# Performance work log

Measured on AMD Instinct MI355X. Metric: run time of the kernel, lower is better.

## Reference

```python
"""Hybrid YOCO-style decoder trunk: multi-scale pooling layers followed by
sliding-window GQA layers with attention sinks that share one K/V.

Inputs:
  x          (BATCH, SEQ, D_MODEL) float32 residual stream
  positions  (BATCH, SEQ) int32 token positions (used for rotary)
  parameters as built in setup_inputs()
Output:
  (BATCH, SEQ, D_MODEL) residual stream after DEPTH layers

Layers 0..N_A-1 : x += PostNorm(PoolMixer(PreNorm(x)));  x += PostNorm(ConvGLU(PreNorm(x)))
Shared K/V      : computed once from the stream after layer N_A-1 (incl. its FFN)
Layers N_A..    : x += PostNorm(SWA_sinks(Wq PreNorm(x), shared K, V));  x += PostNorm(ConvGLU(PreNorm(x)))
"""
import math
import jax, jax.numpy as jnp
from jax import lax

D_MODEL = 1024
BATCH = 8
SEQ = 4096
DEPTH = 4

N_A = DEPTH // 2
N_B = DEPTH - N_A
POOL_WINDOWS = (2, 4, 8, 16)
N_POOL_GROUPS = len(POOL_WINDOWS)
GROUP_CH = D_MODEL // N_POOL_GROUPS
HEAD_DIM = 64
N_Q_HEADS = D_MODEL // HEAD_DIM
N_KV_HEADS = 4
Q_PER_KV = N_Q_HEADS // N_KV_HEADS
WINDOW = 128
BLOCK = 128
ROPE_THETA = 10000.0
ATTN_SCALE = 1.0 / math.sqrt(HEAD_DIM)
NEG_INF = -1e30
D_FF = 2816
CONV_WIDTH = 3
RMS_EPS = 1e-6


def rms_norm(x, g):
    xf = x.astype(jnp.float32)
    y = xf * lax.rsqrt(jnp.mean(xf * xf, axis=-1, keepdims=True) + RMS_EPS)
    return (y * g.astype(jnp.float32)).astype(x.dtype)


def pool_mixer(h, w_pool, scale):
    """Per channel group: causal trailing mean over window w (count excludes padding) minus token,
    then per-group linear map and per-channel scale. h: (B,S,D)."""
    B, S, D = h.shape
    hf = h.astype(jnp.float32)
    csum = jnp.concatenate([jnp.zeros((B, 1, D), jnp.float32), jnp.cumsum(hf, axis=1)], axis=1)
    t = jnp.arange(1, S + 1)
    diffs = []
    for gi, w in enumerate(POOL_WINDOWS):
        sl = slice(gi * GROUP_CH, (gi + 1) * GROUP_CH)
        lo = jnp.maximum(t - w, 0)
        cnt = jnp.minimum(t, w).astype(jnp.float32)
        mean = (csum[:, 1:, sl] - csum[:, lo, sl]) / cnt[None, :, None]
        diffs.append(mean - hf[..., sl])
    d = jnp.stack(diffs, axis=2).astype(h.dtype)
    y = jnp.einsum('bsgc,gcd->bsgd', d, w_pool).reshape(B, S, D)
    return y * scale


def conv_glu_ffn(h, w_in, conv_w, conv_b, w_out):
    """Up-projection -> causal depthwise conv (width 3) -> GeGLU -> down-projection."""
    S = h.shape[1]
    u = h @ w_in
    up = jnp.pad(u, ((0, 0), (CONV_WIDTH - 1, 0), (0, 0)))
    u = sum(conv_w[k] * up[:, k:k + S] for k in range(CONV_WIDTH)) + conv_b
    gate, val = jnp.split(u, 2, axis=-1)
    return (jax.nn.gelu(gate, approximate=True) * val) @ w_out


def rope(x, cos, sin):
    """x: (B,S,H,Dh); cos/sin: (B,S,1,Dh/2). Half-split rotation over the full head dim."""
    xf = x.astype(jnp.float32)
    x1, x2 = jnp.split(xf, 2, axis=-1)
    return jnp.concatenate([x1 * cos - x2 * sin, x2 * cos + x1 * sin], axis=-1).astype(x.dtype)


def rope_tables(positions):
    inv_freq = 1.0 / (ROPE_THETA ** (jnp.arange(0, HEAD_DIM, 2, dtype=jnp.float32) / HEAD_DIM))
    ang = positions.astype(jnp.float32)[..., None] * inv_freq
    return jnp.cos(ang)[:, :, None, :], jnp.sin(ang)[:, :, None, :]


def band_blocks(t):
    """(B,S,Hkv,Dh) -> (B,nb,2*BLOCK,Hkv,Dh): previous block concatenated with own block."""
    B, S = t.shape[:2]
    nb = S // BLOCK
    tb = t.reshape(B, nb, BLOCK, N_KV_HEADS, HEAD_DIM)
    prev = jnp.pad(tb, ((0, 0), (1, 0), (0, 0), (0, 0), (0, 0)))[:, :-1]
    return jnp.concatenate([prev, tb], axis=2).astype(jnp.float32)


def swa_sink_attention(q, kk, vv, sinks):
    """q: (B,S,Hq,Dh) rotated; kk/vv: banded shared keys/values (B,nb,2*BLOCK,Hkv,Dh);
    sinks: (Hq,) per-head sink logits. Causal window of WINDOW keys (t-WINDOW < s <= t)."""
    B, S = q.shape[:2]
    nb = S // BLOCK
    qb = q.reshape(B, nb, BLOCK, N_KV_HEADS, Q_PER_KV, HEAD_DIM).astype(jnp.float32) * ATTN_SCALE
    s = jnp.einsum('bnqhgd,bnkhd->bnhgqk', qb, kk)
    qi = jnp.arange(BLOCK)[:, None]
    kj = jnp.arange(2 * BLOCK)[None, :]
    rel = BLOCK + qi - kj
    blk = jnp.arange(nb)[:, None, None]
    valid = (rel >= 0) & (rel < WINDOW) & (blk * BLOCK + kj - BLOCK >= 0)
    s = jnp.where(valid[None, :, None, None], s, NEG_INF)
    sink = sinks.astype(jnp.float32).reshape(N_KV_HEADS, Q_PER_KV)[None, None, :, :, None, None]
    m = jnp.maximum(jnp.max(s, axis=-1, keepdims=True), sink)
    p = jnp.exp(s - m)
    denom = jnp.sum(p, axis=-1) + jnp.exp(sink - m)[..., 0]
    o = jnp.einsum('bnhgqk,bnkhd->bnhgqd', p, vv) / denom[..., None]
    o = o.transpose(0, 1, 4, 2, 3, 5).reshape(B, S, N_Q_HEADS * HEAD_DIM)
    return o.astype(q.dtype)


def setup_inputs(seed: int = 0) -> dict:
    key = jax.random.key(seed)
    ks = jax.random.split(key, 20)
    f32 = jnp.float32
    D, F = D_MODEL, D_FF
    HQD, HKVD = N_Q_HEADS * HEAD_DIM, N_KV_HEADS * HEAD_DIM

    def gain(k, shape):
        return 1.0 + 0.05 * jax.random.normal(k, shape, f32)

    x = jax.random.normal(ks[0], (BATCH, SEQ, D), f32)
    positions = jnp.broadcast_to(jnp.arange(SEQ, dtype=jnp.int32)[None, :], (BATCH, SEQ))
    return {
        "x": x,
        "positions": positions,
        "mix_pre_g": gain(ks[1], (DEPTH, D)),
        "mix_post_g": gain(ks[2], (DEPTH, D)),
        "pool_w": jax.random.normal(ks[3], (N_A, N_POOL_GROUPS, GROUP_CH, GROUP_CH), f32) * GROUP_CH ** -0.5,
        "pool_scale": 1.0 + 0.1 * jax.random.normal(ks[4], (N_A, D), f32),
        "kv_norm_g": gain(ks[5], (D,)),
        "w_kv": jax.random.normal(ks[6], (D, 2 * HKVD), f32) * D ** -0.5,
        "w_q": jax.random.normal(ks[7], (N_B, D, HQD), f32) * D ** -0.5,
        "w_o": jax.random.normal(ks[8], (N_B, HQD, D), f32) * HQD ** -0.5,
        "sinks": jax.random.normal(ks[9], (N_B, N_Q_HEADS), f32),
        "ffn_pre_g": gain(ks[10], (DEPTH, D)),
        "ffn_post_g": gain(ks[11], (DEPTH, D)),
        "ffn_w_in": jax.random.normal(ks[12], (DEPTH, D, 2 * F), f32) * D ** -0.5,
        "ffn_conv_w": jax.random.normal(ks[13], (DEPTH, CONV_WIDTH, 2 * F), f32) * CONV_WIDTH ** -0.5,
        "ffn_conv_b": 0.01 * jax.random.normal(ks[14], (DEPTH, 2 * F), f32),
        "ffn_w_out": jax.random.normal(ks[15], (DEPTH, F, D), f32) * F ** -0.5,
    }


def reference(x, positions, mix_pre_g, mix_post_g, pool_w, pool_scale, kv_norm_g, w_kv,
              w_q, w_o, sinks, ffn_pre_g, ffn_post_g, ffn_w_in, ffn_conv_w, ffn_conv_b, ffn_w_out):
    B, S, D = x.shape
    cos, sin = rope_tables(positions)
    kk = vv = None
    for layer in range(DEPTH):
        h = rms_norm(x, mix_pre_g[layer])
        if layer < N_A:
            m = pool_mixer(h, pool_w[layer], pool_scale[layer])
        else:
            if layer == N_A:
                hkv = rms_norm(x, kv_norm_g)
                kv = (hkv @ w_kv).reshape(B, S, 2, N_KV_HEADS, HEAD_DIM)
                k_shared = rope(kv[:, :, 0], cos, sin)
                kk, vv = band_blocks(k_shared), band_blocks(kv[:, :, 1])
            j = layer - N_A
            q = rope((h @ w_q[j]).reshape(B, S, N_Q_HEADS, HEAD_DIM), cos, sin)
            m = swa_sink_attention(q, kk, vv, sinks[j]) @ w_o[j]
        x = x + rms_norm(m, mix_post_g[layer])
        f = conv_glu_ffn(rms_norm(x, ffn_pre_g[layer]), ffn_w_in[layer], ffn_conv_w[layer],
                         ffn_conv_b[layer], ffn_w_out[layer])
        x = x + rms_norm(f, ffn_post_g[layer])
    return x
```

## Files before the change

### kernel.hip

```cpp
#include <hip/hip_runtime.h>
#include <hip/hip_cooperative_groups.h>
#include <cstdio>
#include <cstdint>
#include <cmath>
namespace cg = cooperative_groups;

#define LAS __attribute__((address_space(3)))
#define PG8_LAS LAS
typedef unsigned short bf16_t;
typedef short bf16x8 __attribute__((ext_vector_type(8)));
typedef float f32x4 __attribute__((ext_vector_type(4)));
typedef float f32x16 __attribute__((ext_vector_type(16)));
typedef unsigned u32x4 __attribute__((ext_vector_type(4)));
typedef unsigned u32x2 __attribute__((ext_vector_type(2)));
typedef float f32x2_t __attribute__((ext_vector_type(2)));
typedef __bf16 bf16x2_t __attribute__((ext_vector_type(2)));

constexpr int D = 1024, BATCH = 8, SEQ = 4096, M = BATCH * SEQ, DEPTH = 4, NA = 2, FF = 2816, FF2 = 5632;
constexpr int HD = 64, NQH = 16, NKVH = 4, NQKV = 1536;
constexpr float RMS_EPS = 1e-6f;
constexpr float LOG2E = 1.4426950408889634f;

__device__ __forceinline__ unsigned pk2(float lo, float hi) { f32x2_t v = {lo, hi}; bf16x2_t b = __builtin_convertvector(v, bf16x2_t); return __builtin_bit_cast(unsigned, b); }
__device__ __forceinline__ float bf_lo(unsigned u) { return __builtin_bit_cast(float, u << 16); }
__device__ __forceinline__ float bf_hi(unsigned u) { return __builtin_bit_cast(float, u & 0xffff0000u); }
template <int CTRL> __device__ __forceinline__ float dppf(float old, float src) {
    return __builtin_bit_cast(float, __builtin_amdgcn_update_dpp(__builtin_bit_cast(int, old), __builtin_bit_cast(int, src), CTRL, 0xf, 0xf, false));
}
constexpr int DPP_SHR1 = 0x111, DPP_SHR2 = 0x112, DPP_ROR1 = 0x121, DPP_ROR2 = 0x122;
__device__ __forceinline__ float gelu_tanh(float x) {
    const float c1 = -2.0f * 0.7978845608028654f * LOG2E, c2 = c1 * 0.044715f;
    const float t = x * (c1 + c2 * x * x);
    const float e = __builtin_amdgcn_exp2f(t);
    return x * __builtin_amdgcn_rcpf(1.0f + e);
}

namespace pg8 {
constexpr int BM = 256, BK = 64, HALF = 128, HTB = HALF * BK * 2  , STAGE_BYTES = 8 * HTB, NXCD = 8, WGM = 8;
__host__ __device__ __forceinline__ int lds_byte(int r, int c) { const int st = (r >> 4) * 2 + (c >> 5), rr = r & 15, cc = c & 31, ob = rr * 64 + cc * 2; return st * 1024 + (ob ^ (((ob >> 9) & 1) << 5)); }
__host__ __device__ __forceinline__ void stage_rc(int b, int& R, int& C) { const int st = b / 1024, sb = b % 1024, swz = sb ^ (((sb >> 9) & 1) << 5); R = (st >> 1) * 16 + swz / 64; C = (st & 1) * 32 + (swz % 64) / 2; }
__host__ __device__ __forceinline__ int perm32(int rho) { const int n = rho >> 4, i = rho & 15; return 8 * (i >> 2) + 4 * n + (i & 3); }

struct Unit { int pm, pn; };
struct Gemm { const bf16_t* A; const bf16_t* Bt; int lda, ldb, K, acol; };

struct StaticOrder {
    int nM, nN, nwg, G, c;
    __host__ __device__ void init(int M_, int N_, int G_, int c_) { nM = M_ / BM; nN = N_ / BM; nwg = nM * nN; G = G_; c = c_; }
    __host__ __device__ bool next(int i, Unit& u) const {
        const long L = (long)i * G + c; if (L >= nwg) return false;
        int wgid = (int)L; { const int q = nwg / NXCD, r = nwg % NXCD, xcd = wgid % NXCD, off = wgid / NXCD; wgid = (xcd < r ? xcd * (q + 1) : r * (q + 1) + (xcd - r) * q) + off; }
        const int nig = WGM * nN, gid = wgid / nig, fm = gid * WGM, gsz = (nM - fm) < WGM ? (nM - fm) : WGM;
        u.pm = fm + ((wgid % nig) % gsz); u.pn = (wgid % nig) / gsz; return true;
    }
    __device__ __forceinline__ void a_ready(const Unit&) const {}
    __device__ __forceinline__ void done(const Unit&) const {}
};

struct EpiBf16 {
    static constexpr bool PERM = true, AFTER_DRAIN = false;
    bf16_t* O; int ldc;
    __device__ __forceinline__ void operator()(f32x4 (&acc)[2][2][4][2], const Unit& u, int wr, int wc, int fr, int fq, LAS unsigned char*) const {
        const int row0 = u.pm * BM + wr * 64 + fr, col0 = u.pn * BM + wc * 32 + 8 * fq;
#pragma unroll
        for (int ai = 0; ai < 2; ++ai)
#pragma unroll
            for (int m = 0; m < 4; ++m) { bf16_t* rowp = O + (size_t)(row0 + ai * HALF + m * 16) * ldc + col0;
#pragma unroll
                for (int bj = 0; bj < 2; ++bj) { const f32x4 v0 = acc[ai][bj][m][0], v1 = acc[ai][bj][m][1];
                    u32x4 w; w.x = pk2(v0[0], v0[1]); w.y = pk2(v0[2], v0[3]); w.z = pk2(v1[0], v1[1]); w.w = pk2(v1[2], v1[3]);
                    *(u32x4*)(rowp + bj * HALF) = w; } }
    }
};

struct EpiQKV {
    static constexpr bool PERM = true, AFTER_DRAIN = false;
    bf16_t* Q; bf16_t* Kb; bf16_t* Vt; const float* cs; const float* sn;
    __device__ __forceinline__ void operator()(f32x4 (&acc)[2][2][4][2], const Unit& u, int wr, int wc, int fr, int fq, LAS unsigned char*) const {
        if (u.pn <= 4) {
            bf16_t* base; int ld, head;
            if (u.pn < 4) { base = Q; ld = D; head = u.pn * 4 + wc; } else { base = Kb; ld = 256; head = wc; }
#pragma unroll
            for (int ai = 0; ai < 2; ++ai)
#pragma unroll
                for (int m = 0; m < 4; ++m) {
                    const int row = u.pm * BM + ai * HALF + wr * 64 + m * 16 + fr;
                    const float* cp = cs + (size_t)row * 32 + 8 * fq; const float* sp = sn + (size_t)row * 32 + 8 * fq;
                    u32x4 w1, w2;
#pragma unroll
                    for (int n = 0; n < 2; ++n) {
                        const f32x4 c = *(const f32x4*)(cp + 4 * n), s = *(const f32x4*)(sp + 4 * n);
                        const f32x4 x1 = acc[ai][0][m][n], x2 = acc[ai][1][m][n];
                        const f32x4 o1 = x1 * c - x2 * s, o2 = x2 * c + x1 * s;
                        if (n == 0) { w1.x = pk2(o1[0], o1[1]); w1.y = pk2(o1[2], o1[3]); w2.x = pk2(o2[0], o2[1]); w2.y = pk2(o2[2], o2[3]); }
                        else        { w1.z = pk2(o1[0], o1[1]); w1.w = pk2(o1[2], o1[3]); w2.z = pk2(o2[0], o2[1]); w2.w = pk2(o2[2], o2[3]); }
                    }
                    bf16_t* op = base + (size_t)row * ld + head * 64 + 8 * fq;
                    *(u32x4*)op = w1; *(u32x4*)(op + 32) = w2;
                }
        } else {
            const int pos = (fr & 3) + 4 * ((fr >> 3) & 1) + 8 * ((fr >> 2) & 1);
#pragma unroll
            for (int ai = 0; ai < 2; ++ai)
#pragma unroll
                for (int m = 0; m < 4; ++m) {
                    const int row = u.pm * BM + ai * HALF + wr * 64 + m * 16;
                    const int b = row >> 12, s = (row & 4095) + pos;
#pragma unroll
                    for (int bj = 0; bj < 2; ++bj)
#pragma unroll
                        for (int n = 0; n < 2; ++n)
#pragma unroll
                            for (int e = 0; e < 4; ++e) {
                                const int c = bj * HALF + wc * 32 + 8 * fq + 4 * n + e, hk = c >> 6, d = c & 63;
                                Vt[((size_t)((b * NKVH + hk) * HD + d)) * SEQ + s] = (bf16_t)(pk2(acc[ai][bj][m][n][e], 0.f) & 0xffffu);
                            }
                }
        }
    }
};

struct EpiGlu {
    static constexpr bool PERM = true, AFTER_DRAIN = false;
    bf16_t* Aout; const float* cw; const float* cb; float* side;
    __device__ __forceinline__ void operator()(f32x4 (&acc)[2][2][4][2], const Unit& u, int wr, int wc, int fr, int fq, LAS unsigned char* xl) const {
        LAS f32x4* X = (LAS f32x4*)xl;
        const int tc0 = wc * 32 + 8 * fq;
        if (fr >= 14) {
#pragma unroll
            for (int ai = 0; ai < 2; ++ai)
#pragma unroll
                for (int bj = 0; bj < 2; ++bj)
#pragma unroll
                    for (int n = 0; n < 2; ++n) X[((ai * 2 + wr) * 2 + (fr - 14)) * 64 + ((bj * HALF + tc0 + 4 * n) >> 2)] = acc[ai][bj][3][n];
        }
        if (wr == 0 && fr < 2) {
#pragma unroll
            for (int bj = 0; bj < 2; ++bj)
#pragma unroll
                for (int n = 0; n < 2; ++n) *(f32x4*)(side + ((size_t)(u.pm * 4 + fr)) * FF2 + u.pn * 256 + bj * HALF + tc0 + 4 * n) = acc[0][bj][0][n];
        }
        if (wr == 1 && fr >= 14) {
#pragma unroll
            for (int bj = 0; bj < 2; ++bj)
#pragma unroll
                for (int n = 0; n < 2; ++n) *(f32x4*)(side + ((size_t)(u.pm * 4 + 2 + (fr - 14))) * FF2 + u.pn * 256 + bj * HALF + tc0 + 4 * n) = acc[1][bj][3][n];
        }
        asm volatile("s_waitcnt lgkmcnt(0)" ::: "memory"); __builtin_amdgcn_s_barrier(); asm volatile("" ::: "memory");
        const int row0 = u.pm * BM + wr * 64 + fr;
#pragma unroll
        for (int n = 0; n < 2; ++n) {
            const int c0 = u.pn * 128 + tc0 + 4 * n;
            const f32x4 wg0 = *(const f32x4*)(cw + c0), wg1 = *(const f32x4*)(cw + FF2 + c0), wg2 = *(const f32x4*)(cw + 2 * FF2 + c0), bg = *(const f32x4*)(cb + c0);
            const f32x4 wv0 = *(const f32x4*)(cw + FF + c0), wv1 = *(const f32x4*)(cw + FF2 + FF + c0), wv2 = *(const f32x4*)(cw + 2 * FF2 + FF + c0), bv = *(const f32x4*)(cb + FF + c0);
#pragma unroll
            for (int ai = 0; ai < 2; ++ai) {
                const int sidx = ai * 2 + wr;
                f32x4 hg = (f32x4){0.f, 0.f, 0.f, 0.f}, hv = hg;
                if (sidx > 0) { hg = X[((sidx - 1) * 2 + (fr & 1)) * 64 + ((tc0 + 4 * n) >> 2)]; hv = X[((sidx - 1) * 2 + (fr & 1)) * 64 + ((HALF + tc0 + 4 * n) >> 2)]; }
                f32x4 p1g, p2g, p1v, p2v;
#pragma unroll
                for (int e = 0; e < 4; ++e) { p1g[e] = dppf<DPP_ROR1>(hg[e], hg[e]); p2g[e] = dppf<DPP_ROR2>(hg[e], hg[e]); p1v[e] = dppf<DPP_ROR1>(hv[e], hv[e]); p2v[e] = dppf<DPP_ROR2>(hv[e], hv[e]); }
#pragma unroll
                for (int m = 0; m < 4; ++m) {
                    const f32x4 g = acc[ai][0][m][n], v = acc[ai][1][m][n];
                    f32x4 o;
#pragma unroll
                    for (int e = 0; e < 4; ++e) {
                        const float g1 = dppf<DPP_SHR1>(p1g[e], g[e]), g2 = dppf<DPP_SHR2>(p2g[e], g[e]);
                        const float v1 = dppf<DPP_SHR1>(p1v[e], v[e]), v2 = dppf<DPP_SHR2>(p2v[e], v[e]);
                        p1g[e] = dppf<DPP_ROR1>(g[e], g[e]); p2g[e] = dppf<DPP_ROR2>(g[e], g[e]);
                        p1v[e] = dppf<DPP_ROR1>(v[e], v[e]); p2v[e] = dppf<DPP_ROR2>(v[e], v[e]);
                        const float cgv = wg2[e] * g[e] + wg1[e] * g1 + wg0[e] * g2 + bg[e];
                        const float cvv = wv2[e] * v[e] + wv1[e] * v1 + wv0[e] * v2 + bv[e];
                        o[e] = gelu_tanh(cgv) * cvv;
                    }
                    u32x2 w; w.x = pk2(o[0], o[1]); w.y = pk2(o[2], o[3]);
                    *(u32x2*)(Aout + (size_t)(row0 + ai * HALF + m * 16) * FF + u.pn * 128 + tc0 + 4 * n) = w;
                }
                __builtin_amdgcn_sched_barrier(0);
            }
        }
    }
};

template <class Epi, class Sched, bool ALIGN_EPI = false, bool SP2 = false>
__device__ __forceinline__ void gemm_phase(PG8_LAS unsigned char* lds, const Gemm g, const Sched& S, const Epi& E, const int tid) {
    const int wid = __builtin_amdgcn_readfirstlane(tid >> 6), lane = tid & 63, wr = wid >> 2, wc = wid & 3, fr = lane & 15, fq = lane >> 4;
    const int K = g.K, nt = K / BK;
    unsigned voffA[2], voffB[2];
#pragma unroll
    for (int i = 0; i < 2; ++i) { int R, C; stage_rc(tid * 16 + i * 8192, R, C); const int Rb = Epi::PERM ? ((R & ~31) + perm32(R & 31)) : R;
        voffA[i] = (unsigned)(R * g.lda + C) * 2u; voffB[i] = (unsigned)(Rb * g.ldb + C) * 2u; }
    const size_t kstep = (size_t)(BK * 2);
    const size_t hstepA = (size_t)HALF * g.lda * 2, hstepB = (size_t)HALF * g.ldb * 2;
    const size_t tstepA = 2 * hstepA, tstepB = 2 * hstepB;
    const unsigned ldsw = (unsigned)wid * 1024u;
    const int aoff = lds_byte(wr * 64 + fr, fq * 8), boff = lds_byte(wc * 32 + fr, fq * 8);
#define PG8_SA(b, h) (((b) * 2 + (h)) * HTB)
#define PG8_SB(b, h) ((4 + (b) * 2 + (h)) * HTB)
#define PG8_STAGE(bufoff, gbase, voff) do { _Pragma("unroll") for (int _i = 0; _i < 2; ++_i) \
        __builtin_amdgcn_global_load_lds((const unsigned*)((const char*)(gbase) + (voff)[_i]), (PG8_LAS unsigned*)(lds + (bufoff) + ldsw + _i * 8192), 16, 0, 0); } while (0)
#define PG8_LDA(dst, b, h) do { _Pragma("unroll") for (int m = 0; m < 4; ++m) _Pragma("unroll") for (int k = 0; k < 2; ++k) dst[m][k] = *(const PG8_LAS bf16x8*)(lds + PG8_SA(b, h) + aoff + m * 2048 + k * 1024); } while (0)
#define PG8_LDB(dst, b, h) do { _Pragma("unroll") for (int n = 0; n < 2; ++n) _Pragma("unroll") for (int k = 0; k < 2; ++k) dst[n][k] = *(const PG8_LAS bf16x8*)(lds + PG8_SB(b, h) + boff + n * 2048 + k * 1024); } while (0)
#define PG8_MMA(ai, bj, At, Bt) do { __builtin_amdgcn_s_setprio(1); _Pragma("unroll") for (int m = 0; m < 4; ++m) _Pragma("unroll") for (int n = 0; n < 2; ++n) _Pragma("unroll") for (int k = 0; k < 2; ++k) \
        acc[ai][bj][m][n] = __builtin_amdgcn_mfma_f32_16x16x32_bf16(Bt[n][k], At[m][k], acc[ai][bj][m][n], 0, 0, 0); __builtin_amdgcn_s_setprio(0); } while (0)
#define PG8_WAIT_V(n) asm volatile("s_waitcnt vmcnt(" #n ")" ::: "memory")
#define PG8_WAIT_L(n) asm volatile("s_waitcnt lgkmcnt(" #n ")" ::: "memory")
#define PG8_BAR __builtin_amdgcn_s_barrier()
#define PG8_SCHED __builtin_amdgcn_sched_barrier(0)
    Unit cur, nxt; int ui = 0;
    if (!S.next(0, cur)) return;
    f32x4 acc[2][2][4][2];
#pragma unroll
    for (int a = 0; a < 2; ++a)
#pragma unroll
// ... 78 lines not shown
#undef PG8_STAGE
#undef PG8_LDA
#undef PG8_LDB
#undef PG8_MMA
#undef PG8_WAIT_V
#undef PG8_WAIT_L
#undef PG8_BAR
#undef PG8_SCHED
}
}

constexpr size_t MiB = 1u << 20;
constexpr size_t WS_BT1 = 0;
constexpr size_t WS_BT2 = 44 * MiB;
constexpr size_t WS_BTQKV = 66 * MiB;
constexpr size_t WS_BTO = 71 * MiB;
constexpr size_t WS_BTP = 75 * MiB;
constexpr size_t WS_COS = 76 * MiB, WS_SIN = 80 * MiB;
constexpr size_t WS_SIDE = 84 * MiB;
constexpr size_t WS_XN = 96 * MiB;
constexpr size_t WS_T = 160 * MiB;
constexpr size_t WS_K = 224 * MiB, WS_VT = 240 * MiB;
constexpr size_t WS_A = 256 * MiB;
constexpr size_t WS_CTL = 432 * MiB, CTL_BYTES = 65536;
constexpr size_t WS_END = 433 * MiB;

constexpr int LDS_BYTES = 147456;
constexpr int NWAVES = 8;

struct Args {
    const float* x; const int* positions; const float* mix_pre_g; const float* mix_post_g; const float* pool_w; const float* pool_scale;
    const float* kv_norm_g; const float* w_kv; const float* w_q; const float* w_o; const float* sinks; const float* ffn_pre_g; const float* ffn_post_g;
    const float* ffn_w_in; const float* ffn_conv_w; const float* ffn_conv_b; const float* ffn_w_out;
    float* out; unsigned char* ws;
    float inv_freq[32];
    int ph_lo, ph_hi;
};

__device__ __forceinline__ float wave_sum(float v) {
#pragma unroll
    for (int o = 1; o < 64; o <<= 1) v += __shfl_xor(v, o);
    return v;
}

__device__ __forceinline__ void transpose_item(const float* W, int ldw, int k0, int n0, bf16_t* WT, int ldo, int orow0, const float* gk, const float* gn, float cst, LAS float* scr, int lane) {
#pragma unroll 8
    for (int i = 0; i < 32; ++i) { const int kk = 2 * i + (lane >> 5); float v = W[(size_t)(k0 + kk) * ldw + n0 + (lane & 31)]; if (gk) v *= gk[k0 + kk]; scr[kk * 33 + (lane & 31)] = v; }
    asm volatile("s_waitcnt lgkmcnt(0)" ::: "memory");
// ... 243 lines not shown
        if (nloc == 0u) { xcd_barrier_complete(bar, b.x, nloc, nx); b.st[0] = nloc; b.st[1] = nx; }
        const unsigned old = xb_add(&bar[XB_XSUB(b.x)], 1u);
        const unsigned gen = old / nloc;
        if (old + 1u == (gen + 1u) * nloc) {
            __builtin_amdgcn_fence(__ATOMIC_RELEASE, "agent");
            asm volatile("s_waitcnt vmcnt(0)" ::: "memory");
            const unsigned og = xb_add(&bar[XB_TOP], 1u);
            const unsigned tg = og / nx;
            if (og + 1u == (tg + 1u) * nx) xb_add(&bar[XB_TOPGEN], 1u);
            else XB_SPIN(xb_ld(&bar[XB_TOPGEN]) == tg, bar);
            __builtin_amdgcn_fence(__ATOMIC_ACQUIRE, "agent");
            xb_add(&bar[XB_XGEN(b.x)], 1u);
            asm volatile("s_waitcnt vmcnt(0)" ::: "memory");
        } else {
            XB_SPIN(xb_ld(&bar[XB_XGEN(b.x)]) == gen, bar);
            __builtin_amdgcn_fence(__ATOMIC_ACQUIRE, "agent");
            asm volatile("s_waitcnt vmcnt(0)" ::: "memory");
        }
    }
    __syncthreads();
}

enum { T_PRO = 0, T_ROWA, T_DIFF, T_POOLG, T_ROWB, T_QKV, T_ATTN, T_WO, T_GLU, T_FIX, T_DOWN };
constexpr int NPH = 31;
#ifndef PH_MASK
#define PH_MASK 0xFFFF
#endif
#define PH_ON(t) (((PH_MASK) >> (t)) & 1)
__host__ __device__ __forceinline__ void decode_phase(int ph, int& type, int& layer) {
    if (ph == 0) { type = T_PRO; layer = 0; return; }
    if (ph <= 6) { type = (int)((0xA98432ull >> (4 * (ph - 1))) & 15); layer = 0; return; }
    if (ph <= 13) { type = (int)((0xA984321ull >> (4 * (ph - 7))) & 15); layer = 1; return; }
    if (ph <= 29) { type = (int)((0xA9847651ull >> (4 * ((ph - 14) & 7))) & 15); layer = 2 + ((ph - 14) >> 3); return; }
    type = T_ROWA; layer = 4;
}

template <bool COOP>
__global__ void __launch_bounds__(NWAVES * 64, 2) yoco_fwd(Args a) {
    extern __shared__ __attribute__((aligned(16))) unsigned char lds_raw[];
    LAS unsigned char* lds = (LAS unsigned char*)lds_raw;
    const int G = gridDim.x, blk = blockIdx.x;
    const int wave_s = __builtin_amdgcn_readfirstlane(threadIdx.x >> 6);
    volatile LAS unsigned* MISC = (volatile LAS unsigned*)(lds + pg8::STAGE_BYTES + 8192);
    if (threadIdx.x < 16) MISC[threadIdx.x] = 0u;
    __syncthreads();
    XcdBarrier xbar; xbar.bar = (unsigned*)(a.ws + WS_CTL); xbar.x = 0; xbar.st = nullptr;
    if constexpr (COOP) xbar = xcd_barrier_post((unsigned*)(a.ws + WS_CTL), MISC + 8);
    int ph0 = a.ph_lo;
    if (PH_ON(T_PRO) && ph0 == 0) {
        int lane = __builtin_amdgcn_mbcnt_hi(~0u, __builtin_amdgcn_mbcnt_lo(~0u, 0u)); asm volatile("" : "+v"(lane));
        const int wave = wave_s, tid = wave * 64 + lane;
        const int gw = blk * NWAVES + wave, NGW = G * NWAVES;
        unsigned char* ws = a.ws; asm volatile("" : "+s"(ws));
        bf16_t* BT1 = (bf16_t*)(ws + WS_BT1); bf16_t* BT2 = (bf16_t*)(ws + WS_BT2); bf16_t* BTQKV = (bf16_t*)(ws + WS_BTQKV); bf16_t* BTO = (bf16_t*)(ws + WS_BTO); bf16_t* BTP = (bf16_t*)(ws + WS_BTP);
        float* COSB = (float*)(ws + WS_COS); float* SINB = (float*)(ws + WS_SIN); bf16_t* XN = (bf16_t*)(ws + WS_XN);
        {
            LAS float* scr = (LAS float*)(lds + wave * 16384);
            constexpr int I_IN = 16 * 176, I_OUT = 44 * 32, I_Q = 16 * 32, I_KV = 16 * 16, I_O = 16 * 32, I_P = 4 * 8;
            constexpr int NITEMS = 4 * I_IN + 4 * I_OUT + 2 * I_Q + I_KV + 2 * I_O + 8 * I_P;
// ... 20 lines not shown
                { const int lg = r / I_P; r %= I_P; const int l = lg >> 2, grp = lg & 3, kb = r / 8, nbk = r % 8;
                    transpose_item(a.pool_w + (size_t)lg * 256 * 256, 256, kb * 64, nbk * 32, BTP + (size_t)l * D * 256, 256, grp * 256 + nbk * 32, a.mix_pre_g + l * D + grp * 256, a.pool_scale + l * D + grp * 256, 1.0f, scr, lane); }
            }
            for (int idx = blk * (NWAVES * 64) + tid; idx < M * 32; idx += G * NWAVES * 64) {
                const int row = idx >> 5, i = idx & 31;
                const float ang = (float)a.positions[row] * a.inv_freq[i];
                const double ad = (double)ang; const double kq = rint(ad * 0.63661977236758134308); const double rr = ad - kq * 1.57079632679489661923;
                const double r2 = rr * rr;
                const double sv = rr * (1.0 + r2 * (-1.0 / 6 + r2 * (1.0 / 120 + r2 * (-1.0 / 5040 + r2 * (1.0 / 362880 + r2 * (-1.0 / 39916800 + r2 * (1.0 / 6227020800.0)))))));
                const double cv = 1.0 + r2 * (-0.5 + r2 * (1.0 / 24 + r2 * (-1.0 / 720 + r2 * (1.0 / 40320 + r2 * (-1.0 / 3628800 + r2 * (1.0 / 479001600.0 + r2 * (-1.0 / 87178291200.0)))))));
                const int qd = ((int)kq) & 3;
                const double c = (qd == 0) ? cv : (qd == 1) ? -sv : (qd == 2) ? -cv : sv;
                const double s = (qd == 0) ? sv : (qd == 1) ? cv : (qd == 2) ? -sv : -cv;
                COSB[idx] = (float)c; SINB[idx] = (float)s;
            }
            row_phase(a.x, nullptr, nullptr, nullptr, XN, gw, NGW, lane);
        }
        ph0 = 1;
        if (ph0 < a.ph_hi) { if constexpr (COOP) { cg::this_grid().sync(); } }
    }
    int rep = 0; (void)rep;
    for (int ph = ph0 < 1 ? 1 : ph0; ph < a.ph_hi; ++ph) {
        int type, layer; decode_phase(ph, type, layer);
        int lane = __builtin_amdgcn_mbcnt_hi(~0u, __builtin_amdgcn_mbcnt_lo(~0u, 0u)); asm volatile("" : "+v"(lane));
        const int wave = wave_s, tid = wave * 64 + lane;
        const int gw = blk * NWAVES + wave, NGW = G * NWAVES;
        unsigned char* ws = a.ws; asm volatile("" : "+s"(ws));
        bf16_t* BT1 = (bf16_t*)(ws + WS_BT1); bf16_t* BT2 = (bf16_t*)(ws + WS_BT2); bf16_t* BTQKV = (bf16_t*)(ws + WS_BTQKV); bf16_t* BTO = (bf16_t*)(ws + WS_BTO); bf16_t* BTP = (bf16_t*)(ws + WS_BTP);
        float* COSB = (float*)(ws + WS_COS); float* SINB = (float*)(ws + WS_SIN); float* SIDE = (float*)(ws + WS_SIDE);
        bf16_t* XN = (bf16_t*)(ws + WS_XN); bf16_t* TB = (bf16_t*)(ws + WS_T); bf16_t* KB = (bf16_t*)(ws + WS_K); bf16_t* VT = (bf16_t*)(ws + WS_VT);
        bf16_t* AB = (bf16_t*)(ws + WS_A); bf16_t* DB = AB; bf16_t* QO = AB; bf16_t* OB = AB + (size_t)M * D;
        if (false) {
        } else if (PH_ON(T_ROWA) && type == T_ROWA) {
            row_phase(a.out, TB, a.ffn_post_g + (layer - 1) * D, a.out, layer < DEPTH ? XN : nullptr, gw, NGW, lane);
        } else if (PH_ON(T_ROWB) && type == T_ROWB) {
            row_phase(layer == 0 ? a.x : a.out, TB, a.mix_post_g + layer * D, a.out, XN, gw, NGW, lane);
        } else if (PH_ON(T_DIFF) && type == T_DIFF) {
            diff_phase(XN, DB, blk * (NWAVES * 64) + tid, G * NWAVES * 64);
        } else if (PH_ON(T_FIX) && type == T_FIX) {
            fixup_phase(SIDE, a.ffn_conv_w + (size_t)layer * 3 * FF2, a.ffn_conv_b + (size_t)layer * FF2, AB, blk * (NWAVES * 64) + tid, G * NWAVES * 64);
        } else if (PH_ON(T_ATTN) && type == T_ATTN) {
            attn_phase(lds, QO, KB, VT, OB, a.sinks + (layer - 2) * NQH, blk, G, wave, lane, tid);
        } else if (PH_ON(T_GLU) && type == T_GLU) {
            pg8::Gemm g{XN, BT1 + (size_t)layer * FF2 * D, D, D, D, 0}; pg8::StaticOrder S; S.init(M, FF2, G, blk);
            pg8::EpiGlu E{AB, a.ffn_conv_w + (size_t)layer * 3 * FF2, a.ffn_conv_b + (size_t)layer * FF2, SIDE};
            pg8::gemm_phase<pg8::EpiGlu, pg8::StaticOrder, true, true>(lds, g, S, E, tid);
        } else if (PH_ON(T_QKV) && type == T_QKV) {
            pg8::Gemm g{XN, BTQKV + (size_t)(layer - 2) * NQKV * D, D, D, D, 0}; pg8::StaticOrder S; S.init(M, layer == 2 ? NQKV : D, G, blk);
            pg8::EpiQKV E{QO, KB, VT, COSB, SINB};
            pg8::gemm_phase<pg8::EpiQKV, pg8::StaticOrder, true, true>(lds, g, S, E, tid);
        } else if (PH_ON(T_DOWN)) {
            pg8::Gemm g;
            if (type == T_POOLG) g = pg8::Gemm{DB, BTP + (size_t)layer * D * 256, D, 256, 256, 256};
            else if (type == T_WO) g = pg8::Gemm{OB, BTO + (size_t)(layer - 2) * D * D, D, D, D, 0};
            else g = pg8::Gemm{AB, BT2 + (size_t)layer * D * FF, FF, FF, FF, 0};
            pg8::StaticOrder S; S.init(M, D, G, blk);
            pg8::EpiBf16 E{TB, D};
            pg8::gemm_phase<pg8::EpiBf16, pg8::StaticOrder, true, true>(lds, g, S, E, tid);
        }
        if (ph + 1 < a.ph_hi) {
            if constexpr (COOP) { xcd_barrier(xbar); }
        }
#if defined(PROBE_DUP)
        if ((((PROBE_DUP) >> type) & 1) && rep == 0) { rep = 1; --ph; } else rep = 0;
#endif
    }
}

extern "C" void kernel_launch(void* const* d_in, const int* in_sizes, int n_in, void* d_out, int out_size, void* d_ws, size_t ws_size, hipStream_t stream) {
    static int grid = 0;
    static float invf[32];
    if (grid == 0) {
        if (n_in != 17 || out_size != M * D || ws_size < WS_END) { fprintf(stderr, "kernel_launch: unexpected shapes (n_in %d, out %d, ws %zu)\n", n_in, out_size, ws_size); grid = -1; return; }
        int dev = 0, cus = 0, per_cu = 0;
        (void)hipGetDevice(&dev); (void)hipDeviceGetAttribute(&cus, hipDeviceAttributeMultiprocessorCount, dev);
#if defined(MK_PER_PHASE)
        const void* kfn = (const void*)yoco_fwd<false>;
#else
        const void* kfn = (const void*)yoco_fwd<true>;
#endif
        (void)hipFuncSetAttribute(kfn, hipFuncAttributeMaxDynamicSharedMemorySize, LDS_BYTES);
// ... 25 lines not shown
```

Measured before the change: 3.601 ms.

## Fuse residual add and RMS norms into down-projection GEMM epilogues

Removes the separate row-norm phases by computing per-row sum-of-squares inside the N=1024 GEMM epilogues. Partial row statistics are exchanged across the four column tiles of a row block through global memory and an atomic counter spin-wait. The epilogue then applies the post-norm, adds the residual, and writes the next pre-norm bf16 input, dropping the phase count from 31 to 23. The intermediate residual stream is kept in fp16 to cut traffic. The GLU epilogue is also reworked with an A-row permutation so each lane's conv taps sit in registers, plus packed gelu math. Risks include fp16 precision loss on the residual, and a deadlock or timeout if the tiles of one row block are not co-resident.

```diff
diff --git a/kernel.hip b/kernel.hip
--- a/kernel.hip
+++ b/kernel.hip
@@ -22,6 +22,10 @@
 constexpr float LOG2E = 1.4426950408889634f;
 
 __device__ __forceinline__ unsigned pk2(float lo, float hi) { f32x2_t v = {lo, hi}; bf16x2_t b = __builtin_convertvector(v, bf16x2_t); return __builtin_bit_cast(unsigned, b); }
+typedef _Float16 h16x2 __attribute__((ext_vector_type(2)));
+__device__ __forceinline__ unsigned pkh2(float lo, float hi) { h16x2 h = {(_Float16)lo, (_Float16)hi}; return __builtin_bit_cast(unsigned, h); }
+__device__ __forceinline__ float h_lo(unsigned u) { return (float)__builtin_bit_cast(h16x2, u).x; }
+__device__ __forceinline__ float h_hi(unsigned u) { return (float)__builtin_bit_cast(h16x2, u).y; }
 __device__ __forceinline__ float bf_lo(unsigned u) { return __builtin_bit_cast(float, u << 16); }
 __device__ __forceinline__ float bf_hi(unsigned u) { return __builtin_bit_cast(float, u & 0xffff0000u); }
 template <int CTRL> __device__ __forceinline__ float dppf(float old, float src) {
@@ -57,24 +61,102 @@
     __device__ __forceinline__ void done(const Unit&) const {}
 };
 
-struct EpiBf16 {
-    static constexpr bool PERM = true, AFTER_DRAIN = false;
-    bf16_t* O; int ldc;
-    __device__ __forceinline__ void operator()(f32x4 (&acc)[2][2][4][2], const Unit& u, int wr, int wc, int fr, int fq, LAS unsigned char*) const {
-        const int row0 = u.pm * BM + wr * 64 + fr, col0 = u.pn * BM + wc * 32 + 8 * fq;
+struct RowStats {
+    float* xbuf; unsigned* cnt;
+    __device__ __forceinline__ void run(const f32x4 (&v)[2][2][4][2], const Unit& u, int wr, int wc, int fr, int fq, LAS unsigned char* xl, int wid, int lane) const {
+        LAS float* P = (LAS float*)xl;
+        LAS float* S = (LAS float*)(xl + 4096);
 #pragma unroll
         for (int ai = 0; ai < 2; ++ai)
 #pragma unroll
-            for (int m = 0; m < 4; ++m) { bf16_t* rowp = O + (size_t)(row0 + ai * HALF + m * 16) * ldc + col0;
-#pragma unroll
-                for (int bj = 0; bj < 2; ++bj) { const f32x4 v0 = acc[ai][bj][m][0], v1 = acc[ai][bj][m][1];
-                    u32x4 w; w.x = pk2(v0[0], v0[1]); w.y = pk2(v0[2], v0[3]); w.z = pk2(v1[0], v1[1]); w.w = pk2(v1[2], v1[3]);
-                    *(u32x4*)(rowp + bj * HALF) = w; } }
+            for (int m = 0; m < 4; ++m) {
+                float q = 0.f;
+#pragma unroll
+                for (int bj = 0; bj < 2; ++bj)
+#pragma unroll
+                    for (int n = 0; n < 2; ++n) { const f32x4 d = v[ai][bj][m][n]; q += (d[0] * d[0] + d[1] * d[1]) + (d[2] * d[2] + d[3] * d[3]); }
+                q += __shfl_xor(q, 16); q += __shfl_xor(q, 32);
+                if (fq == 0) P[(ai * HALF + wr * 64 + m * 16 + fr) * 4 + wc] = q;
+            }
+        asm volatile("s_waitcnt lgkmcnt(0)" ::: "memory"); __builtin_amdgcn_s_barrier(); asm volatile("" ::: "memory");
+        const int row = wid * 32 + (lane & 31);
+        if (lane < 32) {
+            const float tot = (P[row * 4 + 0] + P[row * 4 + 1]) + (P[row * 4 + 2] + P[row * 4 + 3]);
+            __hip_atomic_store(xbuf + ((size_t)(u.pm * BM + row) * 4 + u.pn), tot, __ATOMIC_RELAXED, __HIP_MEMORY_SCOPE_AGENT);
+        }
+        asm volatile("s_waitcnt vmcnt(0)" ::: "memory");
+        if (lane == 0) __hip_atomic_fetch_add(cnt + 64 * u.pm, 1u, __ATOMIC_RELAXED, __HIP_MEMORY_SCOPE_AGENT);
+        if (wid == 0) {
+            unsigned sp = 0;
+            for (;;) {
+                if ((unsigned)__builtin_amdgcn_readfirstlane(__hip_atomic_load(cnt + 64 * u.pm, __ATOMIC_RELAXED, __HIP_MEMORY_SCOPE_AGENT)) >= 32u) break;
+                if (++sp > (1u << 22)) break;
+                __builtin_amdgcn_s_sleep(1);
+            }
+            __builtin_amdgcn_fence(__ATOMIC_ACQUIRE, "agent");
+        }
+        asm volatile("s_waitcnt vmcnt(0) lgkmcnt(0)" ::: "memory"); __builtin_amdgcn_s_barrier(); asm volatile("" ::: "memory");
+        if (lane < 32) {
+            const float* slot = xbuf + (size_t)(u.pm * BM + row) * 4; float q = 0.f;
+#pragma unroll
+            for (int t = 0; t < 4; ++t) q += __hip_atomic_load(slot + t, __ATOMIC_RELAXED, __HIP_MEMORY_SCOPE_AGENT);
+            S[row] = 1.0f / sqrtf(q * (1.0f / 1024.0f) + RMS_EPS);
+        }
+        asm volatile("s_waitcnt lgkmcnt(0)" ::: "memory"); __builtin_amdgcn_s_barrier(); asm volatile("" ::: "memory");
     }
 };
+struct EpiResNorm {
+    static constexpr bool PERM = false, AFTER_DRAIN = false, APERM = false;
+    const void* xsrc; void* xdst; int src16, dst16; bf16_t* xn; const float* g; RowStats st1, st2;
+    __device__ __forceinline__ void operator()(f32x4 (&acc)[2][2][4][2], const Unit& u, int wr, int wc, int fr_in, int fq_in, LAS unsigned char* xl) const {
+        unsigned ones = ~0u; asm volatile("" : "+s"(ones));
+        int lane = __builtin_amdgcn_mbcnt_hi(ones, __builtin_amdgcn_mbcnt_lo(ones, 0u)); asm volatile("" : "+v"(lane));
+        const int fr = lane & 15, fq = lane >> 4; (void)fr_in; (void)fq_in;
+        const int wid = wr * 4 + wc;
+        const LAS float* S = (const LAS float*)(xl + 4096);
+        const int col0 = u.pn * BM + wc * 32 + 4 * fq;
+        u32x4 pre[2][2][2][2];
+#define RN_LOAD(slot, ai_, mh) do { _Pragma("unroll") for (int mm = 0; mm < 2; ++mm) { const size_t off_ = (size_t)(u.pm * BM + (ai_) * HALF + wr * 64 + ((mh) * 2 + mm) * 16 + fr) * D + col0; \
+            _Pragma("unroll") for (int bj = 0; bj < 2; ++bj) _Pragma("unroll") for (int n = 0; n < 2; ++n) { \
+                if (src16) { const u32x2 h_ = *(const u32x2*)((const unsigned short*)xsrc + off_ + bj * HALF + n * 16); pre[slot][mm][bj][n] = (u32x4){h_.x, h_.y, 0u, 0u}; } \
+                else pre[slot][mm][bj][n] = *(const u32x4*)((const float*)xsrc + off_ + bj * HALF + n * 16); } } } while (0)
+#define RN_APPLY(slot, ai_, mh) do { _Pragma("unroll") for (int mm = 0; mm < 2; ++mm) { const int m_ = (mh) * 2 + mm; const int r_ = (ai_) * HALF + wr * 64 + m_ * 16 + fr; const float sr_ = S[r_]; \
+            const size_t off_ = (size_t)(u.pm * BM + r_) * D + col0; \
+            _Pragma("unroll") for (int bj = 0; bj < 2; ++bj) _Pragma("unroll") for (int n = 0; n < 2; ++n) { const u32x4 p_ = pre[slot][mm][bj][n]; \
+                const f32x4 xs_ = src16 ? (f32x4){h_lo(p_.x), h_hi(p_.x), h_lo(p_.y), h_hi(p_.y)} : __builtin_bit_cast(f32x4, p_); \
+                const f32x4 x1_ = xs_ + acc[ai_][bj][m_][n] * sr_ * *(const f32x4*)(g + col0 + bj * HALF + n * 16); acc[ai_][bj][m_][n] = x1_; \
+                if (dst16) { u32x2 w_; w_.x = pkh2(x1_[0], x1_[1]); w_.y = pkh2(x1_[2], x1_[3]); *(u32x2*)((unsigned short*)xdst + off_ + bj * HALF + n * 16) = w_; } \
+                else *(f32x4*)((float*)xdst + off_ + bj * HALF + n * 16) = x1_; } \
+            asm volatile("" : "+v"(acc[ai_][0][m_][0]), "+v"(acc[ai_][0][m_][1]), "+v"(acc[ai_][1][m_][0]), "+v"(acc[ai_][1][m_][1])); } } while (0)
+        RN_LOAD(0, 0, 0);
+        st1.run(acc, u, wr, wc, fr, fq, xl, wid, lane);
+        {
+            RN_LOAD(1, 0, 1);
+            RN_APPLY(0, 0, 0); asm volatile("" ::: "memory");
+            RN_LOAD(0, 1, 0);
+            RN_APPLY(1, 0, 1); asm volatile("" ::: "memory");
+            RN_LOAD(1, 1, 1);
+            RN_APPLY(0, 1, 0); asm volatile("" ::: "memory");
+            RN_APPLY(1, 1, 1); asm volatile("" ::: "memory");
+        }
+#undef RN_LOAD
+#undef RN_APPLY
+        if (xn) {
+            st2.run(acc, u, wr, wc, fr, fq, xl, wid, lane);
+#pragma unroll
+            for (int ai = 0; ai < 2; ++ai)
+#pragma unroll
+                for (int m = 0; m < 4; ++m) { const int r = ai * HALF + wr * 64 + m * 16 + fr; const float sr = S[r]; const size_t off = (size_t)(u.pm * BM + r) * D + col0;
+#pragma unroll
+                    for (int bj = 0; bj < 2; ++bj)
+#pragma unroll
+                        for (int n = 0; n < 2; ++n) { const f32x4 x1 = acc[ai][bj][m][n]; u32x2 w; w.x = pk2(x1[0] * sr, x1[1] * sr); w.y = pk2(x1[2] * sr, x1[3] * sr); *(u32x2*)(xn + off + bj * HALF + n * 16) = w; } }
+        }
+    }
+};
 
 struct EpiQKV {
-    static constexpr bool PERM = true, AFTER_DRAIN = false;
+    static constexpr bool PERM = true, AFTER_DRAIN = false, APERM = false;
     bf16_t* Q; bf16_t* Kb; bf16_t* Vt; const float* cs; const float* sn;
     __device__ __forceinline__ void operator()(f32x4 (&acc)[2][2][4][2], const Unit& u, int wr, int wc, int fr, int fq, LAS unsigned char*) const {
         if (u.pn <= 4) {
@@ -121,66 +203,76 @@
 };
 
 struct EpiGlu {
-    static constexpr bool PERM = true, AFTER_DRAIN = false;
+    static constexpr bool PERM = true, AFTER_DRAIN = false, APERM = true;
     bf16_t* Aout; const float* cw; const float* cb; float* side;
     __device__ __forceinline__ void operator()(f32x4 (&acc)[2][2][4][2], const Unit& u, int wr, int wc, int fr, int fq, LAS unsigned char* xl) const {
         LAS f32x4* X = (LAS f32x4*)xl;
         const int tc0 = wc * 32 + 8 * fq;
-        if (fr >= 14) {
+        f32x4 W[2][8];
+#define GLU_LOADW(n) do { const int c0 = u.pn * 128 + tc0 + 4 * (n); \
+            W[n][0] = *(const f32x4*)(cw + c0); W[n][1] = *(const f32x4*)(cw + FF2 + c0); W[n][2] = *(const f32x4*)(cw + 2 * FF2 + c0); W[n][3] = *(const f32x4*)(cb + c0); \
+            W[n][4] = *(const f32x4*)(cw + FF + c0); W[n][5] = *(const f32x4*)(cw + FF2 + FF + c0); W[n][6] = *(const f32x4*)(cw + 2 * FF2 + FF + c0); W[n][7] = *(const f32x4*)(cb + FF + c0); } while (0)
+        GLU_LOADW(0);
+        if (fr == 15) {
 #pragma unroll
             for (int ai = 0; ai < 2; ++ai)
 #pragma unroll
                 for (int bj = 0; bj < 2; ++bj)
 #pragma unroll
-                    for (int n = 0; n < 2; ++n) X[((ai * 2 + wr) * 2 + (fr - 14)) * 64 + ((bj * HALF + tc0 + 4 * n) >> 2)] = acc[ai][bj][3][n];
-        }
-        if (wr == 0 && fr < 2) {
+                    for (int n = 0; n < 2; ++n) { X[((ai * 2 + wr) * 2 + 0) * 64 + ((bj * HALF + tc0 + 4 * n) >> 2)] = acc[ai][bj][2][n]; X[((ai * 2 + wr) * 2 + 1) * 64 + ((bj * HALF + tc0 + 4 * n) >> 2)] = acc[ai][bj][3][n]; }
+        }
+        if (wr == 0 && fr == 0) {
 #pragma unroll
             for (int bj = 0; bj < 2; ++bj)
 #pragma unroll
-                for (int n = 0; n < 2; ++n) *(f32x4*)(side + ((size_t)(u.pm * 4 + fr)) * FF2 + u.pn * 256 + bj * HALF + tc0 + 4 * n) = acc[0][bj][0][n];
-        }
-        if (wr == 1 && fr >= 14) {
+                for (int n = 0; n < 2; ++n) { *(f32x4*)(side + ((size_t)(u.pm * 4 + 0)) * FF2 + u.pn * 256 + bj * HALF + tc0 + 4 * n) = acc[0][bj][0][n]; *(f32x4*)(side + ((size_t)(u.pm * 4 + 1)) * FF2 + u.pn * 256 + bj * HALF + tc0 + 4 * n) = acc[0][bj][1][n]; }
+        }
+        if (wr == 1 && fr == 15) {
 #pragma unroll
             for (int bj = 0; bj < 2; ++bj)
 #pragma unroll
-                for (int n = 0; n < 2; ++n) *(f32x4*)(side + ((size_t)(u.pm * 4 + 2 + (fr - 14))) * FF2 + u.pn * 256 + bj * HALF + tc0 + 4 * n) = acc[1][bj][3][n];
+                for (int n = 0; n < 2; ++n) { *(f32x4*)(side + ((size_t)(u.pm * 4 + 2)) * FF2 + u.pn * 256 + bj * HALF + tc0 + 4 * n) = acc[1][bj][2][n]; *(f32x4*)(side + ((size_t)(u.pm * 4 + 3)) * FF2 + u.pn * 256 + bj * HALF + tc0 + 4 * n) = acc[1][bj][3][n]; }
         }
         asm volatile("s_waitcnt lgkmcnt(0)" ::: "memory"); __builtin_amdgcn_s_barrier(); asm volatile("" ::: "memory");
-        const int row0 = u.pm * BM + wr * 64 + fr;
+        const int row0 = u.pm * BM + wr * 64 + 4 * fr;
+        const float c1 = -2.0f * 0.7978845608028654f * LOG2E, c2 = c1 * 0.044715f;
 #pragma unroll
         for (int n = 0; n < 2; ++n) {
-            const int c0 = u.pn * 128 + tc0 + 4 * n;
-            const f32x4 wg0 = *(const f32x4*)(cw + c0), wg1 = *(const f32x4*)(cw + FF2 + c0), wg2 = *(const f32x4*)(cw + 2 * FF2 + c0), bg = *(const f32x4*)(cb + c0);
-            const f32x4 wv0 = *(const f32x4*)(cw + FF + c0), wv1 = *(const f32x4*)(cw + FF2 + FF + c0), wv2 = *(const f32x4*)(cw + 2 * FF2 + FF + c0), bv = *(const f32x4*)(cb + FF + c0);
 #pragma unroll
             for (int ai = 0; ai < 2; ++ai) {
+                if (n == 0 && ai == 1) GLU_LOADW(1);
                 const int sidx = ai * 2 + wr;
-                f32x4 hg = (f32x4){0.f, 0.f, 0.f, 0.f}, hv = hg;
-                if (sidx > 0) { hg = X[((sidx - 1) * 2 + (fr & 1)) * 64 + ((tc0 + 4 * n) >> 2)]; hv = X[((sidx - 1) * 2 + (fr & 1)) * 64 + ((HALF + tc0 + 4 * n) >> 2)]; }
-                f32x4 p1g, p2g, p1v, p2v;
-#pragma unroll
-                for (int e = 0; e < 4; ++e) { p1g[e] = dppf<DPP_ROR1>(hg[e], hg[e]); p2g[e] = dppf<DPP_ROR2>(hg[e], hg[e]); p1v[e] = dppf<DPP_ROR1>(hv[e], hv[e]); p2v[e] = dppf<DPP_ROR2>(hv[e], hv[e]); }
+                f32x4 g2h = (f32x4){0.f, 0.f, 0.f, 0.f}, g3h = g2h, v2h = g2h, v3h = g2h;
+                if (sidx > 0) { g2h = X[((sidx - 1) * 2 + 0) * 64 + ((tc0 + 4 * n) >> 2)]; g3h = X[((sidx - 1) * 2 + 1) * 64 + ((tc0 + 4 * n) >> 2)];
+                                v2h = X[((sidx - 1) * 2 + 0) * 64 + ((HALF + tc0 + 4 * n) >> 2)]; v3h = X[((sidx - 1) * 2 + 1) * 64 + ((HALF + tc0 + 4 * n) >> 2)]; }
+                f32x4 G2, G3, V2, V3;
+#pragma unroll
+                for (int e = 0; e < 4; ++e) { G2[e] = dppf<DPP_SHR1>(g2h[e], acc[ai][0][2][n][e]); G3[e] = dppf<DPP_SHR1>(g3h[e], acc[ai][0][3][n][e]);
+                                              V2[e] = dppf<DPP_SHR1>(v2h[e], acc[ai][1][2][n][e]); V3[e] = dppf<DPP_SHR1>(v3h[e], acc[ai][1][3][n][e]); }
 #pragma unroll
                 for (int m = 0; m < 4; ++m) {
-                    const f32x4 g = acc[ai][0][m][n], v = acc[ai][1][m][n];
-                    f32x4 o;
-#pragma unroll
-                    for (int e = 0; e < 4; ++e) {
-                        const float g1 = dppf<DPP_SHR1>(p1g[e], g[e]), g2 = dppf<DPP_SHR2>(p2g[e], g[e]);
-                        const float v1 = dppf<DPP_SHR1>(p1v[e], v[e]), v2 = dppf<DPP_SHR2>(p2v[e], v[e]);
-                        p1g[e] = dppf<DPP_ROR1>(g[e], g[e]); p2g[e] = dppf<DPP_ROR2>(g[e], g[e]);
-                        p1v[e] = dppf<DPP_ROR1>(v[e], v[e]); p2v[e] = dppf<DPP_ROR2>(v[e], v[e]);
-                        const float cgv = wg2[e] * g[e] + wg1[e] * g1 + wg0[e] * g2 + bg[e];
-                        const float cvv = wv2[e] * v[e] + wv1[e] * v1 + wv0[e] * v2 + bv[e];
-                        o[e] = gelu_tanh(cgv) * cvv;
+                    const f32x4 g0 = acc[ai][0][m][n], v0 = acc[ai][1][m][n];
+                    const f32x4 g1 = (m == 0) ? G3 : acc[ai][0][m - 1 < 0 ? 0 : m - 1][n], gm2 = (m == 0) ? G2 : (m == 1) ? G3 : acc[ai][0][m - 2 < 0 ? 0 : m - 2][n];
+                    const f32x4 v1 = (m == 0) ? V3 : acc[ai][1][m - 1 < 0 ? 0 : m - 1][n], vm2 = (m == 0) ? V2 : (m == 1) ? V3 : acc[ai][1][m - 2 < 0 ? 0 : m - 2][n];
+                    const f32x4 cgv = W[n][3] + W[n][2] * g0 + W[n][1] * g1 + W[n][0] * gm2;
+                    const f32x4 cvv = W[n][7] + W[n][6] * v0 + W[n][5] * v1 + W[n][4] * vm2;
+                    unsigned ow[2];
+#pragma unroll
+                    for (int h = 0; h < 2; ++h) {
+                        const f32x2_t x = {cgv[2 * h], cgv[2 * h + 1]}, y = {cvv[2 * h], cvv[2 * h + 1]};
+                        const f32x2_t t = x * (x * x * c2 + c1);
+                        f32x2_t d; d.x = __builtin_amdgcn_exp2f(t.x); d.y = __builtin_amdgcn_exp2f(t.y); d = d + 1.0f;
+                        f32x2_t r; r.x = __builtin_amdgcn_rcpf(d.x); r.y = __builtin_amdgcn_rcpf(d.y);
+                        const f32x2_t o = (x * y) * r;
+                        ow[h] = pk2(o.x, o.y);
                     }
-                    u32x2 w; w.x = pk2(o[0], o[1]); w.y = pk2(o[2], o[3]);
-                    *(u32x2*)(Aout + (size_t)(row0 + ai * HALF + m * 16) * FF + u.pn * 128 + tc0 + 4 * n) = w;
+                    u32x2 w; w.x = ow[0]; w.y = ow[1];
+                    *(u32x2*)(Aout + (size_t)(row0 + ai * HALF + m) * FF + u.pn * 128 + tc0 + 4 * n) = w;
                 }
                 __builtin_amdgcn_sched_barrier(0);
             }
         }
+#undef GLU_LOADW
     }
 };
 
@@ -191,7 +283,8 @@
     unsigned voffA[2], voffB[2];
 #pragma unroll
     for (int i = 0; i < 2; ++i) { int R, C; stage_rc(tid * 16 + i * 8192, R, C); const int Rb = Epi::PERM ? ((R & ~31) + perm32(R & 31)) : R;
-        voffA[i] = (unsigned)(R * g.lda + C) * 2u; voffB[i] = (unsigned)(Rb * g.ldb + C) * 2u; }
+        const int Ra = Epi::APERM ? ((R & 64) + 4 * (R & 15) + ((R >> 4) & 3)) : R;
+        voffA[i] = (unsigned)(Ra * g.lda + C) * 2u; voffB[i] = (unsigned)(Rb * g.ldb + C) * 2u; }
     const size_t kstep = (size_t)(BK * 2);
     const size_t hstepA = (size_t)HALF * g.lda * 2, hstepB = (size_t)HALF * g.ldb * 2;
     const size_t tstepA = 2 * hstepA, tstepB = 2 * hstepB;
@@ -316,8 +409,10 @@
 constexpr size_t WS_T = 160 * MiB;
 constexpr size_t WS_K = 224 * MiB, WS_VT = 240 * MiB;
 constexpr size_t WS_A = 256 * MiB;
-constexpr size_t WS_CTL = 432 * MiB, CTL_BYTES = 65536;
-constexpr size_t WS_END = 433 * MiB;
+constexpr size_t WS_CTL = 432 * MiB, CTL_BYTES = 4 * MiB;
+constexpr size_t WS_XH = 440 * MiB;
+constexpr size_t WS_END = 504 * MiB;
+constexpr int CW_SEAM = 16384;
 
 constexpr int LDS_BYTES = 147456;
 constexpr int NWAVES = 8;
@@ -607,19 +702,16 @@
 }
 
 enum { T_PRO = 0, T_ROWA, T_DIFF, T_POOLG, T_ROWB, T_QKV, T_ATTN, T_WO, T_GLU, T_FIX, T_DOWN };
-constexpr int NPH = 31;
+constexpr int NPH = 23;
+__host__ __device__ __forceinline__ void decode_phase(int ph, int& type, int& layer) {
+    if (ph == 0) { type = T_PRO; layer = 0; return; }
+    if (ph <= 10) { const int k = (ph - 1) % 5; layer = (ph - 1) / 5; type = (int)((0xA9832ull >> (4 * k)) & 15); return; }
+    const int k = (ph - 11) % 6; layer = 2 + (ph - 11) / 6; type = (int)((0xA98765ull >> (4 * k)) & 15);
+}
 #ifndef PH_MASK
 #define PH_MASK 0xFFFF
 #endif
 #define PH_ON(t) (((PH_MASK) >> (t)) & 1)
-__host__ __device__ __forceinline__ void decode_phase(int ph, int& type, int& layer) {
-    if (ph == 0) { type = T_PRO; layer = 0; return; }
-    if (ph <= 6) { type = (int)((0xA98432ull >> (4 * (ph - 1))) & 15); layer = 0; return; }
-    if (ph <= 13) { type = (int)((0xA984321ull >> (4 * (ph - 7))) & 15); layer = 1; return; }
-    if (ph <= 29) { type = (int)((0xA9847651ull >> (4 * ((ph - 14) & 7))) & 15); layer = 2 + ((ph - 14) >> 3); return; }
-    type = T_ROWA; layer = 4;
-}
-
 template <bool COOP>
 __global__ void __launch_bounds__(NWAVES * 64, 2) yoco_fwd(Args a) {
     extern __shared__ __attribute__((aligned(16))) unsigned char lds_raw[];
@@ -686,7 +778,8 @@
     int rep = 0; (void)rep;
     for (int ph = ph0 < 1 ? 1 : ph0; ph < a.ph_hi; ++ph) {
         int type, layer; decode_phase(ph, type, layer);
-        int lane = __builtin_amdgcn_mbcnt_hi(~0u, __builtin_amdgcn_mbcnt_lo(~0u, 0u)); asm volatile("" : "+v"(lane));
+        unsigned ones = ~0u; asm volatile("" : "+s"(ones));
+        int lane = __builtin_amdgcn_mbcnt_hi(ones, __builtin_amdgcn_mbcnt_lo(ones, 0u)); asm volatile("" : "+v"(lane));
         const int wave = wave_s, tid = wave * 64 + lane;
         const int gw = blk * NWAVES + wave, NGW = G * NWAVES;
         unsigned char* ws = a.ws; asm volatile("" : "+s"(ws));
@@ -695,10 +788,6 @@
         bf16_t* XN = (bf16_t*)(ws + WS_XN); bf16_t* TB = (bf16_t*)(ws + WS_T); bf16_t* KB = (bf16_t*)(ws + WS_K); bf16_t* VT = (bf16_t*)(ws + WS_VT);
         bf16_t* AB = (bf16_t*)(ws + WS_A); bf16_t* DB = AB; bf16_t* QO = AB; bf16_t* OB = AB + (size_t)M * D;
         if (false) {
-        } else if (PH_ON(T_ROWA) && type == T_ROWA) {
-            row_phase(a.out, TB, a.ffn_post_g + (layer - 1) * D, a.out, layer < DEPTH ? XN : nullptr, gw, NGW, lane);
-        } else if (PH_ON(T_ROWB) && type == T_ROWB) {
-            row_phase(layer == 0 ? a.x : a.out, TB, a.mix_post_g + layer * D, a.out, XN, gw, NGW, lane);
         } else if (PH_ON(T_DIFF) && type == T_DIFF) {
             diff_phase(XN, DB, blk * (NWAVES * 64) + tid, G * NWAVES * 64);
         } else if (PH_ON(T_FIX) && type == T_FIX) {
@@ -714,13 +803,19 @@
             pg8::EpiQKV E{QO, KB, VT, COSB, SINB};
             pg8::gemm_phase<pg8::EpiQKV, pg8::StaticOrder, true, true>(lds, g, S, E, tid);
         } else if (PH_ON(T_DOWN)) {
-            pg8::Gemm g;
-            if (type == T_POOLG) g = pg8::Gemm{DB, BTP + (size_t)layer * D * 256, D, 256, 256, 256};
-            else if (type == T_WO) g = pg8::Gemm{OB, BTO + (size_t)(layer - 2) * D * D, D, D, D, 0};
-            else g = pg8::Gemm{AB, BT2 + (size_t)layer * D * FF, FF, FF, FF, 0};
+            pg8::Gemm g; const float* gain; const void* xs = (const void*)(ws + WS_XH); void* xd = (void*)(ws + WS_XH); int s16 = 1, d16 = 1; bf16_t* xno = XN;
+            if (type == T_POOLG) { g = pg8::Gemm{DB, BTP + (size_t)layer * D * 256, D, 256, 256, 256}; gain = a.mix_post_g + layer * D; if (layer == 0) { xs = (const void*)a.x; s16 = 0; } }
+            else if (type == T_WO) { g = pg8::Gemm{OB, BTO + (size_t)(layer - 2) * D * D, D, D, D, 0}; gain = a.mix_post_g + layer * D; }
+            else { g = pg8::Gemm{AB, BT2 + (size_t)layer * D * FF, FF, FF, FF, 0}; gain = a.ffn_post_g + layer * D; if (layer == DEPTH - 1) { xno = nullptr; xd = (void*)a.out; d16 = 0; } }
             pg8::StaticOrder S; S.init(M, D, G, blk);
-            pg8::EpiBf16 E{TB, D};
-            pg8::gemm_phase<pg8::EpiBf16, pg8::StaticOrder, true, true>(lds, g, S, E, tid);
+            unsigned* ctl = (unsigned*)(ws + WS_CTL);
+            int bank = 2 * ph;
+#if defined(PROBE_DUP)
+            if ((((PROBE_DUP) >> type) & 1) && rep == 0) { gain = (const float*)(ws + WS_CTL + 3584 * 1024); bank += 46; }
+#endif
+            pg8::RowStats st1{(float*)(ws + WS_T), ctl + CW_SEAM + bank * 8192}, st2{(float*)(ws + WS_T) + (size_t)M * 4, ctl + CW_SEAM + (bank + 1) * 8192};
+            pg8::EpiResNorm E{xs, xd, s16, d16, xno, gain, st1, st2};
+            pg8::gemm_phase<pg8::EpiResNorm, pg8::StaticOrder, true, true>(lds, g, S, E, tid);
         }
         if (ph + 1 < a.ph_hi) {
             if constexpr (COOP) { xcd_barrier(xbar); }
```

Result: faster. 3.401 ms (-5.5%).
